# Optimization experiments

Measured on AMD Instinct MI355X. Metric: run time of the kernel, lower is better.

Reference implementation:

```python
"""Hybrid autoregressive decoder trunk of DEPTH post-norm (DeepNorm) layers.
Even layers: one combined input projection whose columns are split into
  [retention q | k | v | gate | pooling input]; mixer A = chunkwise multi-scale
  retention (4 heads), mixer B = causal multi-scale pooling (4 channel groups,
  windows 2/4/8/16); outputs concatenated -> one output projection.
Odd layers: mixer C = sliding-window (128) grouped-query attention with learned
  per-head sinks and ALiBi distance penalties, computed in banded 128-blocks.
Every layer: x <- LN(alpha*x + mixer(x)); x <- LN(alpha*x + ConvGLU-FFN(x)).
Input x: (BATCH, SEQ, D_MODEL) float32. Output: (BATCH, SEQ, D_MODEL).
"""
import jax
import jax.numpy as jnp
from jax import lax

D_MODEL = 2048
BATCH = 4
SEQ = 4096
DEPTH = 4

RET_HEAD_DIM = 256
RET_HEADS = (D_MODEL // 2) // RET_HEAD_DIM
RET_WIDTH = RET_HEADS * RET_HEAD_DIM
RET_CHUNK = 128
POOL_WINDOWS = (2, 4, 8, 16)
POOL_WIDTH = D_MODEL - RET_WIDTH
POOL_GROUP = POOL_WIDTH // len(POOL_WINDOWS)
EVEN_IN = 4 * RET_WIDTH + POOL_WIDTH
ATTN_HEAD_DIM = 64
ATTN_Q_HEADS = D_MODEL // ATTN_HEAD_DIM
ATTN_KV_HEADS = ATTN_Q_HEADS // 8
ATTN_GROUP = ATTN_Q_HEADS // ATTN_KV_HEADS
ATTN_Q_WIDTH = ATTN_Q_HEADS * ATTN_HEAD_DIM
ATTN_KV_WIDTH = ATTN_KV_HEADS * ATTN_HEAD_DIM
ODD_IN = ATTN_Q_WIDTH + 2 * ATTN_KV_WIDTH
WINDOW = 128
ATTN_BLOCK = 128
D_FF = 5632
CONV_WIDTH = 3
N_EVEN = (DEPTH + 1) // 2
N_ODD = DEPTH // 2
DEEPNORM_ALPHA = (2 * DEPTH) ** 0.25
DEEPNORM_BETA = (8 * DEPTH) ** -0.25
LN_EPS = 1e-5


def layer_norm(x, g, b):
    xf = x.astype(jnp.float32)
    mu = jnp.mean(xf, axis=-1, keepdims=True)
    var = jnp.mean(jnp.square(xf - mu), axis=-1, keepdims=True)
    return ((xf - mu) * lax.rsqrt(var + LN_EPS) * g + b).astype(x.dtype)


def head_norm(y):
    mu = jnp.mean(y, axis=-1, keepdims=True)
    var = jnp.mean(jnp.square(y - mu), axis=-1, keepdims=True)
    return (y - mu) * lax.rsqrt(var + LN_EPS)


def retention_chunkwise(q, k, v):
    B, S, H, dk = q.shape
    C = RET_CHUNK
    N = S // C
    log_gamma = jnp.log1p(-(2.0 ** (-5.0 - jnp.arange(H, dtype=jnp.float32))))
    qc = q.reshape(B, N, C, H, dk)
    kc = (k * dk ** -0.5).reshape(B, N, C, H, dk)
    vc = v.reshape(B, N, C, H, v.shape[-1])
    pos = jnp.arange(C, dtype=jnp.float32)
    diff = pos[:, None] - pos[None, :]
    decay_in = jnp.where(diff[None] >= 0,
                         jnp.exp(log_gamma[:, None, None] * jnp.maximum(diff, 0.0)[None]), 0.0)
    scores = jnp.einsum('bnihd,bnjhd->bnhij', qc, kc) * decay_in
    inner = jnp.einsum('bnhij,bnjhe->bnihe', scores, vc)
    zeta = jnp.exp(log_gamma[:, None] * (C - 1.0 - pos)[None, :])
    kv = jnp.einsum('bnjhd,hj,bnjhe->bnhde', kc, zeta, vc)
    chunk_decay = jnp.exp(log_gamma * C)[:, None, None]

    def step(state, kv_n):
        return state * chunk_decay + kv_n, state

    init = jnp.zeros((B, H, dk, vc.shape[-1]), jnp.float32)
    _, prev = lax.scan(step, init, jnp.moveaxis(kv, 1, 0))
    prev = jnp.moveaxis(prev, 0, 1)
    xi = jnp.exp(log_gamma[:, None] * (pos + 1.0)[None, :])
    cross = jnp.einsum('bnihd,bnhde,hi->bnihe', qc, prev, xi)
    return (inner + cross).reshape(B, S, H, vc.shape[-1])


def multiscale_pool(u, pool_w, pool_scale):
    B, S, _ = u.shape
    uf = u.astype(jnp.float32)
    cs = jnp.cumsum(uf, axis=1)
    t = jnp.arange(S)
    outs = []
    for gi, w in enumerate(POOL_WINDOWS):
        lo, hi = gi * POOL_GROUP, (gi + 1) * POOL_GROUP
        csg = cs[..., lo:hi]
        lagged = jnp.pad(csg, ((0, 0), (w, 0), (0, 0)))[:, :S]
        count = jnp.minimum(t + 1, w).astype(jnp.float32)[None, :, None]
        pooled = (csg - lagged) / count - uf[..., lo:hi]
        outs.append(pooled @ pool_w[gi].astype(jnp.float32))
    return (jnp.concatenate(outs, axis=-1) * pool_scale.astype(jnp.float32)).astype(u.dtype)


def retention_pool_mixer(x, w_in, pool_w, pool_scale, w_out):
    B, S, _ = x.shape
    h = x @ w_in
    q, k, v, g, u = jnp.split(h, [RET_WIDTH, 2 * RET_WIDTH, 3 * RET_WIDTH, 4 * RET_WIDTH], axis=-1)
    heads = lambda a: a.astype(jnp.float32).reshape(B, S, RET_HEADS, RET_HEAD_DIM)
    y = head_norm(retention_chunkwise(heads(q), heads(k), heads(v))).reshape(B, S, RET_WIDTH)
    y_ret = (jax.nn.silu(g.astype(jnp.float32)) * y).astype(x.dtype)
    y_pool = multiscale_pool(u, pool_w, pool_scale)
    return jnp.concatenate([y_ret, y_pool], axis=-1) @ w_out


def alibi_slopes(n):
    start = 2.0 ** (-8.0 / n)
    return start ** jnp.arange(1, n + 1, dtype=jnp.float32)


def with_prev_block(a):
    pad = [(0, 0), (1, 0)] + [(0, 0)] * (a.ndim - 2)
    prev = jnp.pad(a[:, :-1], pad)
    return jnp.concatenate([prev, a], axis=2)


def swa_sink_attention(x, w_qkv, b_qkv, sinks, w_out):
    B, S, _ = x.shape
    L = ATTN_BLOCK
    NB = S // L
    h = x @ w_qkv + b_qkv
    q, k, v = jnp.split(h, [ATTN_Q_WIDTH, ATTN_Q_WIDTH + ATTN_KV_WIDTH], axis=-1)
    q = q.reshape(B, NB, L, ATTN_KV_HEADS, ATTN_GROUP, ATTN_HEAD_DIM)
    kb = with_prev_block(k.reshape(B, NB, L, ATTN_KV_HEADS, ATTN_HEAD_DIM))
    vb = with_prev_block(v.reshape(B, NB, L, ATTN_KV_HEADS, ATTN_HEAD_DIM))
    scores = jnp.einsum('bnikgd,bnjkd->bnkgij', q, kb).astype(jnp.float32) * ATTN_HEAD_DIM ** -0.5
    i = jnp.arange(L)
    j = jnp.arange(2 * L)
    delta = L + i[:, None] - j[None, :]
    s_pos = jnp.arange(NB)[:, None] * L - L + j[None, :]
    valid = (delta >= 0)[None] & (delta < WINDOW)[None] & (s_pos >= 0)[:, None, :]
    slopes = alibi_slopes(ATTN_Q_HEADS).reshape(ATTN_KV_HEADS, ATTN_GROUP)
    bias = -slopes[:, :, None, None] * delta.astype(jnp.float32)
    scores = jnp.where(valid[None, :, None, None], scores + bias[None, None], -jnp.inf)
    sink = sinks.astype(jnp.float32).reshape(ATTN_KV_HEADS, ATTN_GROUP)[None, None, :, :, None, None]
    m = jnp.maximum(jnp.max(scores, axis=-1, keepdims=True), sink)
    p = jnp.exp(scores - m)
    probs = p / (jnp.sum(p, axis=-1, keepdims=True) + jnp.exp(sink - m))
    o = jnp.einsum('bnkgij,bnjkd->bnikgd', probs.astype(vb.dtype), vb)
    return o.reshape(B, S, ATTN_Q_WIDTH) @ w_out


def conv_glu_ffn(x, w_in, conv_w, conv_b, w_out):
    S = x.shape[1]
    h = x @ w_in
    hp = jnp.pad(h, ((0, 0), (CONV_WIDTH - 1, 0), (0, 0)))
    hc = conv_b + hp[:, 0:S] * conv_w[0]
    for kk in range(1, CONV_WIDTH):
        hc = hc + hp[:, kk:kk + S] * conv_w[kk]
    gate, val = jnp.split(hc, 2, axis=-1)
    return (jax.nn.gelu(gate, approximate=False) * val) @ w_out


def setup_inputs(seed: int = 0) -> dict:
    key = jax.random.key(seed)
    ks = jax.random.split(key, 16)

    def nrm(k, shape, scale):
        return jax.random.normal(k, shape, jnp.float32) * scale

    return {
        'x': nrm(ks[0], (BATCH, SEQ, D_MODEL), 1.0),
        'ln_gain': 1.0 + nrm(ks[1], (DEPTH, 2, D_MODEL), 0.02),
        'ln_bias': nrm(ks[2], (DEPTH, 2, D_MODEL), 0.02),
        'even_w_in': nrm(ks[3], (N_EVEN, D_MODEL, EVEN_IN), D_MODEL ** -0.5),
        'pool_w': nrm(ks[4], (N_EVEN, len(POOL_WINDOWS), POOL_GROUP, POOL_GROUP), POOL_GROUP ** -0.5),
        'pool_scale': 1.0 + nrm(ks[5], (N_EVEN, POOL_WIDTH), 0.1),
        'even_w_out': nrm(ks[6], (N_EVEN, D_MODEL, D_MODEL), DEEPNORM_BETA * D_MODEL ** -0.5),
        'attn_w_qkv': nrm(ks[7], (N_ODD, D_MODEL, ODD_IN), D_MODEL ** -0.5),
        'attn_b_qkv': nrm(ks[8], (N_ODD, ODD_IN), 0.02),
        'attn_sinks': nrm(ks[9], (N_ODD, ATTN_Q_HEADS), 0.5),
        'attn_w_out': nrm(ks[10], (N_ODD, ATTN_Q_WIDTH, D_MODEL), DEEPNORM_BETA * ATTN_Q_WIDTH ** -0.5),
        'ffn_w_in': nrm(ks[11], (DEPTH, D_MODEL, 2 * D_FF), D_MODEL ** -0.5),
        'ffn_conv_w': nrm(ks[12], (DEPTH, CONV_WIDTH, 2 * D_FF), CONV_WIDTH ** -0.5),
        'ffn_conv_b': nrm(ks[13], (DEPTH, 2 * D_FF), 0.02),
        'ffn_w_out': nrm(ks[14], (DEPTH, D_FF, D_MODEL), DEEPNORM_BETA * D_FF ** -0.5),
    }


def reference(x, ln_gain, ln_bias, even_w_in, pool_w, pool_scale, even_w_out,
              attn_w_qkv, attn_b_qkv, attn_sinks, attn_w_out,
              ffn_w_in, ffn_conv_w, ffn_conv_b, ffn_w_out):
    for layer in range(DEPTH):
        li = layer // 2
        if layer % 2 == 0:
            mix = retention_pool_mixer(x, even_w_in[li], pool_w[li], pool_scale[li], even_w_out[li])
        else:
            mix = swa_sink_attention(x, attn_w_qkv[li], attn_b_qkv[li], attn_sinks[li], attn_w_out[li])
        x = layer_norm(DEEPNORM_ALPHA * x + mix, ln_gain[layer, 0], ln_bias[layer, 0])
        ffn = conv_glu_ffn(x, ffn_w_in[layer], ffn_conv_w[layer], ffn_conv_b[layer], ffn_w_out[layer])
        x = layer_norm(DEEPNORM_ALPHA * x + ffn, ln_gain[layer, 1], ln_bias[layer, 1])
    return x
```

## Files before the change

### kernel.hip

```cpp
#include <hip/hip_runtime.h>
#include <hip/hip_cooperative_groups.h>
#include <cstdio>
#include <cstdint>
namespace cg = cooperative_groups;

#define LAS __attribute__((address_space(3)))
typedef unsigned short bf16_t;
typedef short bf16x8 __attribute__((ext_vector_type(8)));
typedef short s16x4 __attribute__((ext_vector_type(4)));
typedef float f32x4 __attribute__((ext_vector_type(4)));
typedef float f32x2 __attribute__((ext_vector_type(2)));
typedef unsigned u32x4 __attribute__((ext_vector_type(4)));
typedef unsigned u32x2 __attribute__((ext_vector_type(2)));
typedef __bf16 bf16x2_t __attribute__((ext_vector_type(2)));

constexpr int NBATCH = 4, SEQ = 4096, M = NBATCH * SEQ, D = 2048;
constexpr int EIN = 5120, OIN = 2560, FF = 5632, FF2 = 11264;
constexpr float ALPHA = 1.6817928305074290f;
constexpr float LN_EPS = 1e-5f;
constexpr float LOG2E = 1.4426950408889634f;

constexpr size_t MiB = 1u << 20;
constexpr size_t WS_EIN = 0 * MiB;
constexpr size_t WS_EOUT = 40 * MiB;
constexpr size_t WS_POOLW = 56 * MiB;
constexpr size_t WS_QKVW = 57 * MiB;
constexpr size_t WS_AOUT = 77 * MiB;
constexpr size_t WS_F1 = 93 * MiB;
constexpr size_t WS_F2 = 269 * MiB;
constexpr size_t WS_XB = 357 * MiB;
constexpr size_t WS_Y = 421 * MiB;
constexpr size_t WS_MIX = 549 * MiB;
constexpr size_t WS_BIG = 613 * MiB;
constexpr size_t WS_HF = WS_BIG;
constexpr size_t WS_ACT = WS_BIG + 352 * MiB;
constexpr size_t WS_H5 = WS_BIG;
constexpr size_t WS_QKV = WS_BIG;
constexpr size_t WS_KVT = WS_BIG + 160 * MiB;
constexpr size_t WS_PREVT = WS_BIG + 288 * MiB;
constexpr size_t WS_POOLED = WS_BIG + 352 * MiB;
constexpr size_t WS_CTL = 1141 * MiB;
constexpr size_t CTL_BYTES = 64 * 1024;
constexpr size_t WS_END = 1142 * MiB;
constexpr int MISC_OFF = 143360;

constexpr int LDS_BYTES = 147456;

__device__ __forceinline__ unsigned pk2(float lo, float hi) { f32x2 v = {lo, hi}; bf16x2_t b = __builtin_convertvector(v, bf16x2_t); return __builtin_bit_cast(unsigned, b); }
__device__ __forceinline__ float bflo(unsigned w) { return __uint_as_float(w << 16); }
__device__ __forceinline__ float bfhi(unsigned w) { return __uint_as_float(w & 0xffff0000u); }
__device__ __forceinline__ float wave_sum(float v) {
#pragma unroll
    for (int o = 1; o < 64; o <<= 1) v += __shfl_xor(v, o);
    return v;
}
typedef short v4i16_t __attribute__((ext_vector_type(4)));
__device__ __forceinline__ s16x4 vtr(const LAS unsigned char* p) { return __builtin_bit_cast(s16x4, __builtin_amdgcn_ds_read_tr16_b64_v4i16((LAS v4i16_t*)p)); }
__device__ __forceinline__ bf16x8 cat8(s16x4 lo, s16x4 hi) { return (bf16x8){lo[0], lo[1], lo[2], lo[3], hi[0], hi[1], hi[2], hi[3]}; }
__device__ __forceinline__ f32x4 mfma16(bf16x8 a, bf16x8 b, f32x4 c) { return __builtin_amdgcn_mfma_f32_16x16x32_bf16(a, b, c, 0, 0, 0); }
__device__ __forceinline__ f32x2 gelu_pk(f32x2 v) {
    const f32x2 av = __builtin_elementwise_abs(v), d = av * 0.2316418882f + 1.0f;
    f32x2 t; t.x = __builtin_amdgcn_rcpf(d.x); t.y = __builtin_amdgcn_rcpf(d.y);
    f32x2 q = t * 0.5307027145f + (-0.7265760135f); q = q * t + 0.7107068705f; q = q * t + (-0.142248368f); q = q * t + 0.127414796f; q = q * t;
    const f32x2 s = (v * v) * (-0.72134752044f);
    f32x2 e; e.x = __builtin_amdgcn_exp2f(s.x); e.y = __builtin_amdgcn_exp2f(s.y);
    const f32x2 m = v * (q * e), r = v - m;
    f32x2 o; o.x = v.x < 0.f ? m.x : r.x; o.y = v.y < 0.f ? m.y : r.y; return o;
}

namespace pg8 {
constexpr int BM = 256, BK = 64, HALF = 128, HTB = HALF * BK * 2, STAGE_BYTES = 8 * HTB, NXCD = 8, WGM = 8;
__host__ __device__ __forceinline__ int lds_byte(int r, int c) { const int st = (r >> 4) * 2 + (c >> 5), rr = r & 15, cc = c & 31, ob = rr * 64 + cc * 2; return st * 1024 + (ob ^ (((ob >> 9) & 1) << 5)); }
__host__ __device__ __forceinline__ void stage_rc(int b, int& R, int& C) { const int st = b / 1024, sb = b % 1024, swz = sb ^ (((sb >> 9) & 1) << 5); R = (st >> 1) * 16 + swz / 64; C = (st & 1) * 32 + (swz % 64) / 2; }
__host__ __device__ __forceinline__ int perm32(int rho) { const int n = rho >> 4, i = rho & 15; return 8 * (i >> 2) + 4 * n + (i & 3); }

struct Unit { int pm, pn; };
struct Gemm { const bf16_t* A; const bf16_t* Bt; int lda, ldb, K, a_pn_off; };

struct StaticOrder {
    int nM, nN, nwg, G, c;
    __device__ void init(int M_, int N_, int G_, int c_) { nM = M_ / BM; nN = N_ / BM; nwg = nM * nN; G = G_; c = c_; }
    __device__ bool next(int i, Unit& u) const {
        const long L = (long)i * G + c; if (L >= nwg) return false;
        int wgid = (int)L; { const int q = nwg / NXCD, r = nwg % NXCD, xcd = wgid % NXCD, off = wgid / NXCD; wgid = (xcd < r ? xcd * (q + 1) : r * (q + 1) + (xcd - r) * q) + off; }
        const int nig = WGM * nN, gid = wgid / nig, fm = gid * WGM, gsz = (nM - fm) < WGM ? (nM - fm) : WGM;
        u.pm = fm + ((wgid % nig) % gsz); u.pn = (wgid % nig) / gsz; return true;
    }
};

struct EpiBf16 {
    static constexpr bool PERM = true;
    bf16_t* O; int ldc; const float* bias; const float* scale; int ocol_off;
    __device__ __forceinline__ void operator()(const f32x4 (&acc)[2][2][4][2], const Unit& u, int wr, int wc, int fr, int fq) const {
        const int row0 = u.pm * BM + wr * 64 + fr; const int bcol0 = u.pn * BM + wc * 32 + 8 * fq; const int col0 = ocol_off + bcol0;
        f32x4 bv[2][2], sv[2][2];
#pragma unroll
        for (int bj = 0; bj < 2; ++bj)
#pragma unroll
            for (int n = 0; n < 2; ++n) { bv[bj][n] = bias ? *(const f32x4*)(bias + bcol0 + bj * HALF + 4 * n) : (f32x4){0.f, 0.f, 0.f, 0.f};
                                          sv[bj][n] = scale ? *(const f32x4*)(scale + bcol0 + bj * HALF + 4 * n) : (f32x4){1.f, 1.f, 1.f, 1.f}; }
#pragma unroll
        for (int ai = 0; ai < 2; ++ai)
#pragma unroll
            for (int m = 0; m < 4; ++m) { bf16_t* rowp = O + (size_t)(row0 + ai * HALF + m * 16) * ldc + col0;
#pragma unroll
                for (int bj = 0; bj < 2; ++bj) { f32x4 v0 = (acc[ai][bj][m][0] + bv[bj][0]) * sv[bj][0], v1 = (acc[ai][bj][m][1] + bv[bj][1]) * sv[bj][1];
                    u32x4 w; w.x = pk2(v0[0], v0[1]); w.y = pk2(v0[2], v0[3]); w.z = pk2(v1[0], v1[1]); w.w = pk2(v1[2], v1[3]);
                    *(u32x4*)(rowp + bj * HALF) = w; } }
    }
};
struct EpiRes {
    static constexpr bool PERM = false;
    const float* X; float* Y;
    __device__ __forceinline__ void operator()(const f32x4 (&acc)[2][2][4][2], const Unit& u, int wr, int wc, int fr, int fq) const {
        const int row0 = u.pm * BM + wr * 64 + fr, col0 = u.pn * BM + wc * 32 + 4 * fq;
#pragma unroll
        for (int ai = 0; ai < 2; ++ai)
#pragma unroll
            for (int m = 0; m < 4; ++m) { const size_t off = (size_t)(row0 + ai * HALF + m * 16) * D + col0;
#pragma unroll
                for (int bj = 0; bj < 2; ++bj)
#pragma unroll
                    for (int n = 0; n < 2; ++n) { const f32x4 xv = *(const f32x4*)(X + off + bj * HALF + n * 16); *(f32x4*)(Y + off + bj * HALF + n * 16) = xv * ALPHA + acc[ai][bj][m][n]; }
                asm volatile("" ::: "memory"); }
    }
};

__device__ __forceinline__ float dpp_ror1(float v) { return __int_as_float(__builtin_amdgcn_update_dpp(0, __float_as_int(v), 0x121, 0xf, 0xf, false)); }
__device__ __forceinline__ float dpp_ror2(float v) { return __int_as_float(__builtin_amdgcn_update_dpp(0, __float_as_int(v), 0x122, 0xf, 0xf, false)); }
struct EpiConvGlu {
    static constexpr bool PERM = true;
    bf16_t* ACT; float* HALO; const float* cw; const float* cb; LAS float* xbuf;
    __device__ __forceinline__ void operator()(const f32x4 (&acc)[2][2][4][2], const Unit& u, int wr, int wc, int fr, int fq) const {
        const int cl = 32 * wc + 8 * fq;
        if (fr >= 14) {
#pragma unroll
            for (int ai = 0; ai < 2; ++ai)
#pragma unroll
                for (int bj = 0; bj < 2; ++bj)
#pragma unroll
                    for (int n = 0; n < 2; ++n) *(LAS f32x4*)(xbuf + ((((ai * 2 + wr) * 2 + bj) * 2 + (fr - 14)) * 128 + cl + 4 * n)) = acc[ai][bj][3][n];
        }
        if (wr == 0 && fr < 2) {
#pragma unroll
            for (int bj = 0; bj < 2; ++bj)
#pragma unroll
                for (int n = 0; n < 2; ++n) *(f32x4*)(HALO + (size_t)(u.pm * 4 + fr) * FF2 + u.pn * 256 + bj * 128 + cl + 4 * n) = acc[0][bj][0][n];
        }
        if (wr == 1 && fr >= 14) {
#pragma unroll
            for (int bj = 0; bj < 2; ++bj)
#pragma unroll
                for (int n = 0; n < 2; ++n) *(f32x4*)(HALO + (size_t)(u.pm * 4 + fr - 12) * FF2 + u.pn * 256 + bj * 128 + cl + 4 * n) = acc[1][bj][3][n];
        }
        asm volatile("s_waitcnt lgkmcnt(0)" ::: "memory"); __builtin_amdgcn_s_barrier(); asm volatile("" ::: "memory");
        const int row0 = u.pm * BM + wr * 64 + fr;
#pragma unroll
        for (int n = 0; n < 2; ++n) {
            const int ch = u.pn * 128 + cl + 4 * n;
            f32x4 w[2][3], bb[2];
#pragma unroll
            for (int bj = 0; bj < 2; ++bj) { bb[bj] = *(const f32x4*)(cb + bj * FF + ch);
#pragma unroll
                for (int k = 0; k < 3; ++k) w[bj][k] = *(const f32x4*)(cw + (size_t)k * FF2 + bj * FF + ch); }
#pragma unroll
            for (int ai = 0; ai < 2; ++ai)
#pragma unroll
                for (int m = 0; m < 4; ++m) {
                    f32x4 cv[2];
#pragma unroll
                    for (int bj = 0; bj < 2; ++bj) {
                        const f32x4 cur = acc[ai][bj][m][n]; f32x4 p1, p2;
                        if (m > 0) { const f32x4 pb = acc[ai][bj][m > 0 ? m - 1 : 0][n];
#pragma unroll
                            for (int j = 0; j < 4; ++j) { const float a1 = dpp_ror1(cur[j]), a2 = dpp_ror2(cur[j]), b1 = dpp_ror1(pb[j]), b2 = dpp_ror2(pb[j]); p1[j] = fr >= 1 ? a1 : b1; p2[j] = fr >= 2 ? a2 : b2; }
                        } else {
                            f32x4 x1 = (f32x4){0.f, 0.f, 0.f, 0.f}, x2 = x1;
                            if (wr == 1 || ai == 1) { const int sai = (wr == 1) ? ai : 0, swr = (wr == 1) ? 0 : 1; const LAS float* xp = xbuf + (((sai * 2 + swr) * 2 + bj) * 2) * 128 + cl + 4 * n;
                                x1 = *(const LAS f32x4*)(xp + 128); x2 = *(const LAS f32x4*)(xp + (fr & 1) * 128); }
#pragma unroll
                            for (int j = 0; j < 4; ++j) { const float a1 = dpp_ror1(cur[j]), a2 = dpp_ror2(cur[j]); p1[j] = fr >= 1 ? a1 : x1[j]; p2[j] = fr >= 2 ? a2 : x2[j]; }
                        }
                        cv[bj] = bb[bj] + w[bj][0] * p2 + w[bj][1] * p1 + w[bj][2] * cur;
                    }
                    const f32x2 g0 = gelu_pk((f32x2){cv[0][0], cv[0][1]}), g1 = gelu_pk((f32x2){cv[0][2], cv[0][3]});
                    u32x2 o; o.x = pk2(g0.x * cv[1][0], g0.y * cv[1][1]); o.y = pk2(g1.x * cv[1][2], g1.y * cv[1][3]);
                    *(u32x2*)(ACT + (size_t)(row0 + ai * HALF + m * 16) * FF + ch) = o;
                }
        }
    }
};

template <class Epi, bool ALIGN_EPI = true>
__device__ __forceinline__ void gemm_phase(LAS unsigned char* lds, const Gemm g, const StaticOrder& S, const Epi& E) {
    int tid = threadIdx.x; asm volatile("" : "+v"(tid));
    const int wid = __builtin_amdgcn_readfirstlane(tid >> 6), lane = tid & 63, wr = wid >> 2, wc = wid & 3, fr = lane & 15, fq = lane >> 4;
    const int K = g.K, nt = K / BK;
    unsigned voffA[2], voffB[2];
#pragma unroll
    for (int i = 0; i < 2; ++i) { int R, C; stage_rc(tid * 16 + i * 8192, R, C); const int Rb = Epi::PERM ? ((R & ~31) + perm32(R & 31)) : R;
        voffA[i] = (unsigned)(R * g.lda + C) * 2u; voffB[i] = (unsigned)(Rb * g.ldb + C) * 2u; }
    const size_t kstep = (size_t)(BK * 2);
    const size_t hA = (size_t)HALF * g.lda * 2, hB = (size_t)HALF * g.ldb * 2;
    const unsigned ldsw = (unsigned)wid * 1024u;
    const int aoff = lds_byte(wr * 64 + fr, fq * 8), boff = lds_byte(wc * 32 + fr, fq * 8);
#define PG8_SA(b, h) (((b) * 2 + (h)) * HTB)
#define PG8_SB(b, h) ((4 + (b) * 2 + (h)) * HTB)
#define PG8_STAGE(bufoff, gbase, voff) do { _Pragma("unroll") for (int _i = 0; _i < 2; ++_i) \
        __builtin_amdgcn_global_load_lds((const unsigned*)((const char*)(gbase) + (voff)[_i]), (LAS unsigned*)(lds + (bufoff) + ldsw + _i * 8192), 16, 0, 0); } while (0)
#define PG8_LDA(dst, b, h) do { _Pragma("unroll") for (int m = 0; m < 4; ++m) _Pragma("unroll") for (int k = 0; k < 2; ++k) dst[m][k] = *(const LAS bf16x8*)(lds + PG8_SA(b, h) + aoff + m * 2048 + k * 1024); } while (0)
#define PG8_LDB(dst, b, h) do { _Pragma("unroll") for (int n = 0; n < 2; ++n) _Pragma("unroll") for (int k = 0; k < 2; ++k) dst[n][k] = *(const LAS bf16x8*)(lds + PG8_SB(b, h) + boff + n * 2048 + k * 1024); } while (0)
#define PG8_MMA(ai, bj, At, Bt) do { __builtin_amdgcn_s_setprio(1); _Pragma("unroll") for (int m = 0; m < 4; ++m) _Pragma("unroll") for (int n = 0; n < 2; ++n) _Pragma("unroll") for (int k = 0; k < 2; ++k) \
        acc[ai][bj][m][n] = __builtin_amdgcn_mfma_f32_16x16x32_bf16(Bt[n][k], At[m][k], acc[ai][bj][m][n], 0, 0, 0); __builtin_amdgcn_s_setprio(0); } while (0)
#define PG8_WAIT_V(n) asm volatile("s_waitcnt vmcnt(" #n ")" ::: "memory")
#define PG8_WAIT_L(n) asm volatile("s_waitcnt lgkmcnt(" #n ")" ::: "memory")
#define PG8_BAR __builtin_amdgcn_s_barrier()
#define PG8_SCHED __builtin_amdgcn_sched_barrier(0)
    Unit cur, nxt; int ui = 0;
    if (!S.next(0, cur)) return;
    f32x4 acc[2][2][4][2];
#pragma unroll
    for (int a = 0; a < 2; ++a)
#pragma unroll
        for (int b = 0; b < 2; ++b)
#pragma unroll
            for (int m = 0; m < 4; ++m)
#pragma unroll
                for (int n = 0; n < 2; ++n) acc[a][b][m][n] = (f32x4){0.f, 0.f, 0.f, 0.f};
    bf16x8 At[4][2], B0[2][2], B1[2][2];
    const char* cA = (const char*)g.A + ((size_t)cur.pm * BM * g.lda + (size_t)cur.pn * g.a_pn_off) * 2; const char* cB = (const char*)g.Bt + (size_t)cur.pn * BM * g.ldb * 2;
    PG8_STAGE(PG8_SB(0, 0), cB, voffB); PG8_STAGE(PG8_SB(0, 1), cB + hB, voffB); PG8_STAGE(PG8_SA(0, 0), cA, voffA); PG8_STAGE(PG8_SA(0, 1), cA + hA, voffA);
    if (wr == 1) PG8_BAR;
    PG8_WAIT_V(2); PG8_BAR;
    PG8_STAGE(PG8_SB(1, 0), cB + kstep, voffB); PG8_STAGE(PG8_SA(1, 0), cA + kstep, voffA); PG8_STAGE(PG8_SB(1, 1), cB + hB + kstep, voffB);
    PG8_WAIT_V(6); PG8_BAR;
    for (;;) {
        const bool has_next = S.next(ui + 1, nxt);
        const char* nA = has_next ? (const char*)g.A + ((size_t)nxt.pm * BM * g.lda + (size_t)nxt.pn * g.a_pn_off) * 2 : cA; const char* nB = has_next ? (const char*)g.Bt + (size_t)nxt.pn * BM * g.ldb * 2 : cB;
        for (int t = 0; t < nt; t += 2) {
            const bool last = (t == nt - 2);
            const char* a1 = cA + (size_t)(t + 1) * kstep;
            const char* a2 = last ? nA : cA + (size_t)(t + 2) * kstep; const char* b2 = last ? nB : cB + (size_t)(t + 2) * kstep;
            const char* a3 = a2 + kstep; const char* b3 = b2 + kstep;
            PG8_LDB(B0, 0, 0); PG8_LDB(B1, 0, 1); PG8_SCHED; PG8_LDA(At, 0, 0); PG8_STAGE(PG8_SA(1, 1), a1 + hA, voffA);
            PG8_WAIT_V(8); PG8_WAIT_L(0); PG8_BAR; PG8_MMA(0, 0, At, B0); PG8_MMA(0, 1, At, B1); PG8_BAR; PG8_SCHED;
            PG8_LDA(At, 0, 1); PG8_STAGE(PG8_SB(0, 0), b2, voffB); PG8_STAGE(PG8_SB(0, 1), b2 + hB, voffB); PG8_STAGE(PG8_SA(0, 0), a2, voffA);
            PG8_WAIT_V(8); PG8_WAIT_L(0); PG8_BAR; PG8_MMA(1, 0, At, B0); PG8_MMA(1, 1, At, B1); PG8_BAR; PG8_SCHED;
            PG8_LDB(B0, 1, 0); PG8_LDB(B1, 1, 1); PG8_SCHED; PG8_LDA(At, 1, 0); PG8_STAGE(PG8_SA(0, 1), a2 + hA, voffA);
            PG8_WAIT_V(8); PG8_WAIT_L(0); PG8_BAR; PG8_MMA(0, 0, At, B0); PG8_MMA(0, 1, At, B1); PG8_BAR; PG8_SCHED;
            PG8_LDA(At, 1, 1); PG8_STAGE(PG8_SB(1, 0), b3, voffB); PG8_STAGE(PG8_SB(1, 1), b3 + hB, voffB); PG8_STAGE(PG8_SA(1, 0), a3, voffA);
            PG8_WAIT_V(8); PG8_WAIT_L(0); PG8_BAR; PG8_MMA(1, 0, At, B0); PG8_MMA(1, 1, At, B1); PG8_BAR; PG8_SCHED;
        }
        if constexpr (ALIGN_EPI) { if (wr == 0) PG8_BAR; }
        E(acc, cur, wr, wc, fr, fq);
        if (!has_next) break;
#pragma unroll
        for (int a = 0; a < 2; ++a)
#pragma unroll
            for (int b = 0; b < 2; ++b)
#pragma unroll
                for (int m = 0; m < 4; ++m)
#pragma unroll
                    for (int n = 0; n < 2; ++n) acc[a][b][m][n] = (f32x4){0.f, 0.f, 0.f, 0.f};
        cur = nxt; cA = nA; cB = nB; ++ui;
        if constexpr (ALIGN_EPI) { if (wr == 1) PG8_BAR; }
    }
    PG8_WAIT_V(0);
    if constexpr (!ALIGN_EPI) { if (wr == 0) PG8_BAR; }
    PG8_BAR;
#undef PG8_SA
#undef PG8_SB
#undef PG8_STAGE
#undef PG8_LDA
#undef PG8_LDB
#undef PG8_MMA
#undef PG8_WAIT_V
#undef PG8_WAIT_L
#undef PG8_BAR
#undef PG8_SCHED
}
}

#define XB_TMO      128
#define XB_XCNT(j)  (256  + 64 * (j))
#define XB_XSUB(j)  (1280 + 64 * (j))
#define XB_XGEN(j)  (2304 + 64 * (j))
#define XB_TOP      3328
#define XB_TOPGEN   3392
#define XCD_BAR_WORDS 3456
#define XB_SPIN_CAP (1u << 22)
__device__ __forceinline__ unsigned xb_ld(unsigned* p)              { return __hip_atomic_load(p, __ATOMIC_RELAXED, __HIP_MEMORY_SCOPE_AGENT); }
__device__ __forceinline__ unsigned xb_add(unsigned* p, unsigned v) { return __hip_atomic_fetch_add(p, v, __ATOMIC_RELAXED, __HIP_MEMORY_SCOPE_AGENT); }
__device__ __forceinline__ unsigned xb_xcc_id() { return (unsigned)__builtin_amdgcn_s_getreg((3 << 11) | 20) & 0xFu; }
#define XB_SPIN(cond, bar) do { unsigned _sp = 0; while (cond) { __builtin_amdgcn_s_sleep(1); \
    if ((++_sp & 255u) == 0u) { if (xb_ld(&(bar)[XB_TMO])) break; if (_sp > XB_SPIN_CAP) { atomicAdd(&(bar)[XB_TMO], 1u); break; } } } } while (0)
struct XcdBarrier { unsigned* bar; unsigned x; volatile LAS unsigned* st; };
__device__ __forceinline__ XcdBarrier xcd_barrier_post(unsigned* bar, volatile LAS unsigned* st) {
    XcdBarrier b; b.bar = bar; b.x = xb_xcc_id(); b.st = st;
    if (threadIdx.x == 0) (void)xb_add(&bar[XB_XCNT(b.x)], 1u);
    return b;
}
__device__ __forceinline__ void xcd_barrier_complete(unsigned* bar, unsigned x, unsigned& nloc, unsigned& nx) {
    const unsigned G = gridDim.x * gridDim.y * gridDim.z;
    unsigned sum, cnt, mine, sp = 0u;
    for (;;) {
        sum = 0u; cnt = 0u; mine = 0u;
#pragma unroll
        for (unsigned j = 0; j < 16; ++j) { const unsigned c = xb_ld(&bar[XB_XCNT(j)]); sum += c; cnt += (c > 0u) ? 1u : 0u; mine = (j == x) ? c : mine; }
        if (sum == G) break;
        __builtin_amdgcn_s_sleep(1);
        if ((++sp & 255u) == 0u) { if (xb_ld(&bar[XB_TMO])) break; if (sp > XB_SPIN_CAP) { atomicAdd(&bar[XB_TMO], 1u); break; } }
    }
    nloc = mine > 0u ? mine : 1u; nx = cnt > 0u ? cnt : 1u;
}
__device__ __forceinline__ void xcd_barrier(const XcdBarrier& b) {
    asm volatile("s_waitcnt vmcnt(0)" ::: "memory");
    __syncthreads();
    if (threadIdx.x == 0) {
        unsigned* bar = b.bar;
        __builtin_amdgcn_s_waitcnt(0);
        unsigned nloc = b.st[0], nx = b.st[1];
        if (nloc == 0u) { xcd_barrier_complete(bar, b.x, nloc, nx); b.st[0] = nloc; b.st[1] = nx; }
        const unsigned old = xb_add(&bar[XB_XSUB(b.x)], 1u);
        const unsigned gen = old / nloc;
        if (old + 1u == (gen + 1u) * nloc) {
            __builtin_amdgcn_fence(__ATOMIC_RELEASE, "agent");
            asm volatile("s_waitcnt vmcnt(0)" ::: "memory");
            const unsigned og = xb_add(&bar[XB_TOP], 1u);
            const unsigned tg = og / nx;
            if (og + 1u == (tg + 1u) * nx) xb_add(&bar[XB_TOPGEN], 1u);
            else XB_SPIN(xb_ld(&bar[XB_TOPGEN]) == tg, bar);
            __builtin_amdgcn_fence(__ATOMIC_ACQUIRE, "agent");
            xb_add(&bar[XB_XGEN(b.x)], 1u);
            asm volatile("s_waitcnt vmcnt(0)" ::: "memory");
        } else {
            XB_SPIN(xb_ld(&bar[XB_XGEN(b.x)]) == gen, bar);
            __builtin_amdgcn_fence(__ATOMIC_ACQUIRE, "agent");
// ... 201 lines not shown
    const Frame F = relaunder(F0);
    for (int it = F.bid * 512 + F.tid; it < 16 * 16384; it += F.G * 512) {
        const int bh = it >> 14, e4 = it & 16383, b = bh >> 2, h = bh & 3; const float cd = __builtin_amdgcn_exp2f(ret_lg2(h) * 128.0f);
        f32x4 st = (f32x4){0.f, 0.f, 0.f, 0.f};
#pragma unroll 4
        for (int n = 0; n < 31; ++n) { const size_t u = (size_t)((b * 32 + n) * 4 + h);
            st = st * cd + *(const f32x4*)(KVT + u * 65536 + (size_t)e4 * 4);
            u32x2 o; o.x = pk2(st[0], st[1]); o.y = pk2(st[2], st[3]); *(u32x2*)(PREVT + (u + 4) * 65536 + (size_t)e4 * 4) = o; }
    }
}
__device__ __forceinline__ void ret_out_phase(const Frame& F0, const bf16_t* H5, const bf16_t* PREVT, bf16_t* MIX) {
    const Frame F = relaunder(F0);
    LAS unsigned char* Kt = F.lds; LAS unsigned char* Vt = F.lds + 128 * RRS;
    const int lane = F.lane, r = lane & 15, g4 = lane >> 4, qq = r >> 2, pp = r & 3, w = F.wave;
    for (int u = F.bid; u < 512; u += F.G) {
        const int h = u & 3, n = (u >> 2) & 31, b = u >> 7, tok0 = b * SEQ + n * 128; const float lg2 = ret_lg2(h);
        for (int c = F.tid; c < 128 * 32; c += 512) { const int row = c >> 5, ch = c & 31; const bf16_t* src = H5 + (size_t)(tok0 + row) * EIN + 1024 + h * 256 + ch * 8;
            *(LAS u32x4*)(Kt + row * RRS + ch * 16) = *(const u32x4*)src; *(LAS u32x4*)(Vt + row * RRS + ch * 16) = *(const u32x4*)(src + 1024); }
        const int i = 16 * w + r;
        bf16x8 Qf[8];
        { const bf16_t* qp = H5 + (size_t)(tok0 + i) * EIN + h * 256 + 8 * g4;
#pragma unroll
          for (int kk = 0; kk < 8; ++kk) Qf[kk] = *(const bf16x8*)(qp + 32 * kk); }
        __syncthreads();
        u32x2 P[8];
#pragma unroll
        for (int tj = 0; tj < 8; ++tj) {
            P[tj] = (u32x2){0u, 0u};
            if (tj <= w) { f32x4 acc = (f32x4){0.f, 0.f, 0.f, 0.f}; const LAS unsigned char* kp = Kt + (16 * tj + r) * RRS + 16 * g4;
#pragma unroll
                for (int kk = 0; kk < 8; ++kk) acc = mfma16(*(const LAS bf16x8*)(kp + 64 * kk), Qf[kk], acc);
                float pv[4];
#pragma unroll
                for (int jj = 0; jj < 4; ++jj) { const int j = 16 * tj + 4 * g4 + jj; pv[jj] = (i >= j) ? acc[jj] * 0.0625f * __builtin_amdgcn_exp2f(lg2 * (float)(i - j)) : 0.f; }
                P[tj].x = pk2(pv[0], pv[1]); P[tj].y = pk2(pv[2], pv[3]); }
        }
        __syncthreads();
        f32x4 acc[16];
#pragma unroll
        for (int te = 0; te < 16; ++te) acc[te] = (f32x4){0.f, 0.f, 0.f, 0.f};
        if (n > 0) {
#pragma unroll
            for (int half = 0; half < 2; ++half) {
                for (int c = F.tid; c < 128 * 32; c += 512) { const int row = c >> 5, ch = c & 31;
                    *(LAS u32x4*)(Kt + row * RRS + ch * 16) = *(const u32x4*)(PREVT + (size_t)u * 65536 + (size_t)(128 * half + row) * 256 + ch * 8); }
                __syncthreads();
#pragma unroll
                for (int te = 0; te < 8; ++te) { const LAS unsigned char* pq = Kt + (16 * te + r) * RRS + 16 * g4;
#pragma unroll
                    for (int kk = 0; kk < 8; ++kk) acc[8 * half + te] = mfma16(*(const LAS bf16x8*)(pq + 64 * kk), Qf[kk], acc[8 * half + te]);
                    asm volatile("" : "+v"(acc[8 * half + te])); }
                __syncthreads();
            }
            const float xi = __builtin_amdgcn_exp2f(lg2 * (float)(i + 1));
#pragma unroll
            for (int te = 0; te < 16; ++te) acc[te] = acc[te] * xi;
        }
#pragma unroll
        for (int pr = 0; pr < 4; ++pr) {
            if (2 * pr <= w) { const u32x4 bw = (u32x4){P[2 * pr].x, P[2 * pr].y, P[2 * pr + 1].x, P[2 * pr + 1].y}; const bf16x8 bfrag = __builtin_bit_cast(bf16x8, bw);
                const LAS unsigned char* v0 = Vt + (32 * pr + 4 * g4 + qq) * RRS + 8 * pp;
#pragma unroll
                for (int te = 0; te < 16; ++te) { acc[te] = mfma16(cat8(vtr(v0 + 32 * te), vtr(v0 + 16 * RRS + 32 * te)), bfrag, acc[te]); if ((te & 3) == 3) asm volatile("" : "+v"(acc[te])); } }
        }
        float s = 0.f;
#pragma unroll
        for (int te = 0; te < 16; ++te) s += (acc[te][0] + acc[te][1]) + (acc[te][2] + acc[te][3]);
        s += __shfl_xor(s, 16); s += __shfl_xor(s, 32);
        const float mean = s * (1.f / 256.f); float s2 = 0.f;
#pragma unroll
        for (int te = 0; te < 16; ++te) { acc[te] = acc[te] - mean; s2 += (acc[te][0] * acc[te][0] + acc[te][1] * acc[te][1]) + (acc[te][2] * acc[te][2] + acc[te][3] * acc[te][3]); }
        s2 += __shfl_xor(s2, 16); s2 += __shfl_xor(s2, 32);
        const float rstd = 1.0f / sqrtf(s2 * (1.f / 256.f) + LN_EPS);
        const bf16_t* gp = H5 + (size_t)(tok0 + i) * EIN + 3072 + h * 256 + 4 * g4; bf16_t* op = MIX + (size_t)(tok0 + i) * D + h * 256 + 4 * g4;
#pragma unroll
        for (int te = 0; te < 16; ++te) { const u32x2 gw = *(const u32x2*)(gp + 16 * te); float gv[4] = {bflo(gw.x), bfhi(gw.x), bflo(gw.y), bfhi(gw.y)}; float ov[4];
#pragma unroll
            for (int jj = 0; jj < 4; ++jj) { const float sg = gv[jj] / (1.0f + __builtin_amdgcn_exp2f(-gv[jj] * LOG2E)); ov[jj] = sg * acc[te][jj] * rstd; }
            u32x2 o; o.x = pk2(ov[0], ov[1]); o.y = pk2(ov[2], ov[3]); *(u32x2*)(op + 16 * te) = o; }
        __syncthreads();
    }
}

__global__ void __launch_bounds__(512, 2) fwd_megakernel(Args args) {
    extern __shared__ __attribute__((aligned(16))) unsigned char lds_raw[];
    cg::grid_group grid = cg::this_grid();
    Frame F; F.lds = (LAS unsigned char*)lds_raw; F.tid = threadIdx.x; F.lane = F.tid & 63; F.wave = __builtin_amdgcn_readfirstlane(F.tid >> 6); F.G = gridDim.x; F.bid = blockIdx.x;
    unsigned char* ws = args.ws;
    bf16_t* XB = (bf16_t*)(ws + WS_XB); float* Y = (float*)(ws + WS_Y); bf16_t* MIX = (bf16_t*)(ws + WS_MIX);
    float* HALO = (float*)(ws + WS_HF); bf16_t* ACT = (bf16_t*)(ws + WS_ACT); bf16_t* H5 = (bf16_t*)(ws + WS_H5); bf16_t* QKV = (bf16_t*)(ws + WS_QKV);
    float* KVT = (float*)(ws + WS_KVT); bf16_t* PREVT = (bf16_t*)(ws + WS_PREVT); bf16_t* POOLED = (bf16_t*)(ws + WS_POOLED);
    float* XF = args.out;

    for (int u = F.tid; u < (LDS_BYTES - MISC_OFF) / 4; u += 512) ((LAS unsigned*)(F.lds + MISC_OFF))[u] = 0u;
    __syncthreads();
    const XcdBarrier bar = xcd_barrier_post((unsigned*)(ws + WS_CTL), (volatile LAS unsigned*)(F.lds + MISC_OFF));
#define GRID_BAR() xcd_barrier(bar)

    p0_prologue(F, args);
    grid.sync();

    for (int layer = 0; layer < 4; ++layer) {
        const int li = layer >> 1;
        const float* xres = (layer == 0) ? args.in[0] : XF;
        if ((layer & 1) == 0) {
            {
                pg8::Gemm g{XB, (const bf16_t*)(ws + WS_EIN) + (size_t)li * EIN * D, D, D, D, 0}; pg8::StaticOrder S; S.init(M, EIN, F.G, F.bid);
                pg8::EpiBf16 E{H5, EIN, nullptr, nullptr, 0};
                pg8::gemm_phase<pg8::EpiBf16, true>(F.lds, g, S, E);
            }
            GRID_BAR();
            ret_kv_phase(F, H5, KVT);
            pooled_phase(F, H5, POOLED);
            GRID_BAR();
            ret_scan_phase(F, KVT, PREVT);
            {
                pg8::Gemm g{POOLED, (const bf16_t*)(ws + WS_POOLW) + (size_t)li * 1024 * 256, 1024, 256, 256, 256}; pg8::StaticOrder S; S.init(M, 1024, F.G, F.bid);
                pg8::EpiBf16 E{MIX, D, nullptr, args.in[5] + (size_t)li * 1024, 1024};
                pg8::gemm_phase<pg8::EpiBf16, true>(F.lds, g, S, E);
            }
            GRID_BAR();
            ret_out_phase(F, H5, PREVT, MIX);
            GRID_BAR();
            {
                pg8::Gemm g{MIX, (const bf16_t*)(ws + WS_EOUT) + (size_t)li * D * D, D, D, D, 0}; pg8::StaticOrder S; S.init(M, D, F.G, F.bid);
                pg8::EpiRes E{xres, Y};
                pg8::gemm_phase<pg8::EpiRes, true>(F.lds, g, S, E);
            }
        } else {
            {
                pg8::Gemm g{XB, (const bf16_t*)(ws + WS_QKVW) + (size_t)li * OIN * D, D, D, D, 0}; pg8::StaticOrder S; S.init(M, OIN, F.G, F.bid);
                pg8::EpiBf16 E{QKV, OIN, args.in[8] + (size_t)li * OIN, nullptr, 0};
                pg8::gemm_phase<pg8::EpiBf16, true>(F.lds, g, S, E);
            }
            GRID_BAR();
            attn_phase(F, QKV, args.in[9] + li * 32, MIX);
            GRID_BAR();
            {
                pg8::Gemm g{MIX, (const bf16_t*)(ws + WS_AOUT) + (size_t)li * D * D, D, D, D, 0}; pg8::StaticOrder S; S.init(M, D, F.G, F.bid);
                pg8::EpiRes E{xres, Y};
                pg8::gemm_phase<pg8::EpiRes, true>(F.lds, g, S, E);
            }
        }
        GRID_BAR();
        ln_phase(F, Y, args.in[1] + (size_t)(layer * 2 + 0) * D, args.in[2] + (size_t)(layer * 2 + 0) * D, XF, XB);
        GRID_BAR();
        {
            pg8::Gemm g{XB, (const bf16_t*)(ws + WS_F1) + (size_t)layer * FF2 * D, D, D, D, 0}; pg8::StaticOrder S; S.init(M, FF2, F.G, F.bid);
            pg8::EpiConvGlu E{ACT, HALO, args.in[12] + (size_t)layer * 3 * FF2, args.in[13] + (size_t)layer * FF2, (LAS float*)(F.lds + 131072)};
            pg8::gemm_phase<pg8::EpiConvGlu, true>(F.lds, g, S, E);
        }
        GRID_BAR();
        conv_fixup_phase(F, HALO, args.in[12] + (size_t)layer * 3 * FF2, args.in[13] + (size_t)layer * FF2, ACT);
        GRID_BAR();
        {
            pg8::Gemm g{ACT, (const bf16_t*)(ws + WS_F2) + (size_t)layer * D * FF, FF, FF, FF, 0}; pg8::StaticOrder S; S.init(M, D, F.G, F.bid);
            pg8::EpiRes E{XF, Y};
            pg8::gemm_phase<pg8::EpiRes, true>(F.lds, g, S, E);
        }
        GRID_BAR();
        ln_phase(F, Y, args.in[1] + (size_t)(layer * 2 + 1) * D, args.in[2] + (size_t)(layer * 2 + 1) * D, XF, XB);
        GRID_BAR();
    }
}

extern "C" void kernel_launch(void* const* d_in, const int* in_sizes, int n_in, void* d_out, int out_size, void* d_ws, size_t ws_size, hipStream_t stream) {
    static int grid = 0;
    if (grid == 0) {
        if (n_in != 15 || out_size != M * D || ws_size < WS_END) { fprintf(stderr, "kernel_launch: unexpected problem: n_in %d out %d ws %zu (need %zu)\n", n_in, out_size, ws_size, (size_t)WS_END); grid = -1; return; }
        int dev = 0, cus = 0, per_cu = 0;
        hipGetDevice(&dev); hipDeviceGetAttribute(&cus, hipDeviceAttributeMultiprocessorCount, dev);
        if (hipFuncSetAttribute((const void*)fwd_megakernel, hipFuncAttributeMaxDynamicSharedMemorySize, LDS_BYTES) != hipSuccess) { fprintf(stderr, "kernel_launch: hipFuncSetAttribute failed\n"); grid = -1; return; }
        if (hipOccupancyMaxActiveBlocksPerMultiprocessor(&per_cu, (const void*)fwd_megakernel, 512, LDS_BYTES) != hipSuccess || per_cu < 1) { fprintf(stderr, "kernel_launch: occupancy query says %d\n", per_cu); per_cu = 1; }
        (void)hipGetLastError();
        grid = cus;
    }
    if (grid < 0) return;
    Args a{};
    for (int i = 0; i < 15; ++i) a.in[i] = (const float*)d_in[i];
    a.out = (float*)d_out; a.ws = (unsigned char*)d_ws;
    if (hipMemsetAsync((char*)d_ws + WS_CTL, 0, CTL_BYTES, stream) != hipSuccess) { fprintf(stderr, "kernel_launch: memset failed\n"); return; }
    void* kargs[] = {&a};
    hipError_t e = hipLaunchCooperativeKernel((const void*)fwd_megakernel, dim3(grid), dim3(512), kargs, LDS_BYTES, stream);
    if (e != hipSuccess) fprintf(stderr, "kernel_launch: cooperative launch failed: %s (grid %d)\n", hipGetErrorString(e), grid);
}
```

Before: 7.060 ms.

## Fuse residual-add and LayerNorm into output GEMM epilogues via cross-workgroup row stats

The residual-add-plus-LayerNorm step after the mixer and FFN output projections moves into the GEMM epilogue. A panel schedule places all eight column tiles of a row panel on concurrently running workgroups. Each tile computes per-row partial mean and M2, publishes them through global atomic slots, and spin-waits on a per-panel counter before normalizing and writing XF and XB directly. This removes the separate ln_phase, one grid barrier and the Y round-trip per sublayer. It depends on exactly 256 co-resident workgroups and adds spin-wait stalls, with a fallback to the old path for other grid sizes.

After: 6.742 ms. 1.05x faster.

```diff
diff --git a/kernel.hip b/kernel.hip
--- a/kernel.hip
+++ b/kernel.hip
@@ -40,8 +40,10 @@
 constexpr size_t WS_PREVT = WS_BIG + 288 * MiB;
 constexpr size_t WS_POOLED = WS_BIG + 352 * MiB;
 constexpr size_t WS_CTL = 1141 * MiB;
-constexpr size_t CTL_BYTES = 64 * 1024;
-constexpr size_t WS_END = 1142 * MiB;
+constexpr size_t CTL_BYTES = 256 * 1024;
+constexpr int CW_LN = 4096;
+constexpr size_t WS_XCH = 1142 * MiB;
+constexpr size_t WS_END = 1150 * MiB;
 constexpr int MISC_OFF = 143360;
 
 constexpr int LDS_BYTES = 147456;
@@ -91,7 +93,7 @@
 struct EpiBf16 {
     static constexpr bool PERM = true;
     bf16_t* O; int ldc; const float* bias; const float* scale; int ocol_off;
-    __device__ __forceinline__ void operator()(const f32x4 (&acc)[2][2][4][2], const Unit& u, int wr, int wc, int fr, int fq) const {
+    __device__ __forceinline__ void operator()(f32x4 (&acc)[2][2][4][2], const Unit& u, int wr, int wc, int fr, int fq, int wid, int lane) const {
         const int row0 = u.pm * BM + wr * 64 + fr; const int bcol0 = u.pn * BM + wc * 32 + 8 * fq; const int col0 = ocol_off + bcol0;
         f32x4 bv[2][2], sv[2][2];
 #pragma unroll
@@ -112,7 +114,7 @@
 struct EpiRes {
     static constexpr bool PERM = false;
     const float* X; float* Y;
-    __device__ __forceinline__ void operator()(const f32x4 (&acc)[2][2][4][2], const Unit& u, int wr, int wc, int fr, int fq) const {
+    __device__ __forceinline__ void operator()(f32x4 (&acc)[2][2][4][2], const Unit& u, int wr, int wc, int fr, int fq, int wid, int lane) const {
         const int row0 = u.pm * BM + wr * 64 + fr, col0 = u.pn * BM + wc * 32 + 4 * fq;
 #pragma unroll
         for (int ai = 0; ai < 2; ++ai)
@@ -131,7 +133,7 @@
 struct EpiConvGlu {
     static constexpr bool PERM = true;
     bf16_t* ACT; float* HALO; const float* cw; const float* cb; LAS float* xbuf;
-    __device__ __forceinline__ void operator()(const f32x4 (&acc)[2][2][4][2], const Unit& u, int wr, int wc, int fr, int fq) const {
+    __device__ __forceinline__ void operator()(f32x4 (&acc)[2][2][4][2], const Unit& u, int wr, int wc, int fr, int fq, int wid, int lane) const {
         const int cl = 32 * wc + 8 * fq;
         if (fr >= 14) {
 #pragma unroll
@@ -191,8 +193,82 @@
     }
 };
 
-template <class Epi, bool ALIGN_EPI = true>
-__device__ __forceinline__ void gemm_phase(LAS unsigned char* lds, const Gemm g, const StaticOrder& S, const Epi& E) {
+struct PanelOrder {
+    int c;
+    __device__ bool next(int i, Unit& u) const { if (i >= 2) return false; const int x = c & 7, j = c >> 3; u.pm = 32 * i + 4 * x + (j & 3); u.pn = j >> 2; return true; }
+};
+struct EpiResLn {
+    static constexpr bool PERM = false;
+    const float* X; float* XF; bf16_t* XB; const float* g; const float* b; unsigned long long* slots; unsigned* cnt; LAS unsigned char* tl;
+    __device__ __forceinline__ void operator()(f32x4 (&acc)[2][2][4][2], const Unit& u, int wr, int wc, int fr, int fq, int wid, int lane) const {
+        LAS f32x2* P = (LAS f32x2*)tl; LAS f32x2* S = (LAS f32x2*)(tl + 8192);
+        const int row0 = u.pm * BM + wr * 64 + fr, col0 = u.pn * BM + wc * 32 + 4 * fq;
+#pragma unroll
+        for (int ai = 0; ai < 2; ++ai)
+#pragma unroll
+            for (int m = 0; m < 4; ++m) { const size_t off = (size_t)(row0 + ai * HALF + m * 16) * D + col0;
+#pragma unroll
+                for (int bj = 0; bj < 2; ++bj)
+#pragma unroll
+                    for (int n = 0; n < 2; ++n) { const f32x4 xv = *(const f32x4*)(X + off + bj * HALF + n * 16); acc[ai][bj][m][n] = xv * ALPHA + acc[ai][bj][m][n]; }
+                asm volatile("" : "+v"(acc[ai][0][m][0]), "+v"(acc[ai][0][m][1]), "+v"(acc[ai][1][m][0]), "+v"(acc[ai][1][m][1]));
+                float s = 0.f;
+#pragma unroll
+                for (int bj = 0; bj < 2; ++bj)
+#pragma unroll
+                    for (int n = 0; n < 2; ++n) { const f32x4 x = acc[ai][bj][m][n]; s += (x[0] + x[1]) + (x[2] + x[3]); }
+                s += __shfl_xor(s, 16); s += __shfl_xor(s, 32);
+                const float mw = s * (1.0f / 64.0f); float q = 0.f;
+#pragma unroll
+                for (int bj = 0; bj < 2; ++bj)
+#pragma unroll
+                    for (int n = 0; n < 2; ++n) { const f32x4 d = acc[ai][bj][m][n] - mw; q += (d[0] * d[0] + d[1] * d[1]) + (d[2] * d[2] + d[3] * d[3]); }
+                q += __shfl_xor(q, 16); q += __shfl_xor(q, 32);
+                if (fq == 0) P[(ai * HALF + wr * 64 + m * 16 + fr) * 4 + wc] = (f32x2){mw, q};
+            }
+        asm volatile("s_waitcnt lgkmcnt(0)" ::: "memory"); __builtin_amdgcn_s_barrier(); asm volatile("" ::: "memory");
+        const int row = wid * 32 + (lane & 31);
+        unsigned long long* slot = slots + ((size_t)(u.pm * BM + row) * 8);
+        if (lane < 32) {
+            const f32x2 a = P[row * 4 + 0], b4 = P[row * 4 + 1], c = P[row * 4 + 2], d = P[row * 4 + 3];
+            const float mt = (a.x + b4.x + c.x + d.x) * 0.25f;
+            const float da = a.x - mt, db = b4.x - mt, dc = c.x - mt, dd = d.x - mt;
+            const float m2 = (a.y + b4.y) + (c.y + d.y) + 64.0f * ((da * da + db * db) + (dc * dc + dd * dd));
+            __hip_atomic_store(slot + u.pn, ((unsigned long long)__float_as_uint(m2) << 32) | __float_as_uint(mt), __ATOMIC_RELAXED, __HIP_MEMORY_SCOPE_AGENT);
+        }
+        asm volatile("s_waitcnt vmcnt(0)" ::: "memory");
+        unsigned* cw = cnt + 64 * u.pm;
+        if (lane == 0) __hip_atomic_fetch_add(cw, 1u, __ATOMIC_RELAXED, __HIP_MEMORY_SCOPE_AGENT);
+        if (wid == 0) {
+            unsigned sp = 0;
+            while ((unsigned)__builtin_amdgcn_readfirstlane(__hip_atomic_load(cw, __ATOMIC_RELAXED, __HIP_MEMORY_SCOPE_AGENT)) < 64u) { __builtin_amdgcn_s_sleep(1); if (++sp > (1u << 24)) break; }
+            __builtin_amdgcn_fence(__ATOMIC_ACQUIRE, "agent");
+        }
+        asm volatile("s_waitcnt vmcnt(0) lgkmcnt(0)" ::: "memory"); __builtin_amdgcn_s_barrier(); asm volatile("" ::: "memory");
+        if (lane < 32) {
+            float mt[8], m2[8]; float ms = 0.f;
+#pragma unroll
+            for (int t = 0; t < 8; ++t) { const unsigned long long w = __hip_atomic_load(slot + t, __ATOMIC_RELAXED, __HIP_MEMORY_SCOPE_AGENT); mt[t] = __uint_as_float((unsigned)w); m2[t] = __uint_as_float((unsigned)(w >> 32)); ms += mt[t]; }
+            const float mean = ms * 0.125f; float q = 0.f;
+#pragma unroll
+            for (int t = 0; t < 8; ++t) { const float dm = mt[t] - mean; q += m2[t] + 256.0f * dm * dm; }
+            S[row] = (f32x2){mean, 1.0f / sqrtf(q * (1.0f / 2048.0f) + LN_EPS)};
+        }
+        asm volatile("s_waitcnt lgkmcnt(0)" ::: "memory"); __builtin_amdgcn_s_barrier(); asm volatile("" ::: "memory");
+#pragma unroll
+        for (int bj = 0; bj < 2; ++bj)
+#pragma unroll
+            for (int n = 0; n < 2; ++n) { const f32x4 gg = *(const f32x4*)(g + col0 + bj * HALF + n * 16), bb = *(const f32x4*)(b + col0 + bj * HALF + n * 16);
+#pragma unroll
+                for (int ai = 0; ai < 2; ++ai)
+#pragma unroll
+                    for (int m = 0; m < 4; ++m) { const int r = ai * HALF + wr * 64 + m * 16 + fr; const f32x2 sr = S[r]; const size_t off = (size_t)(u.pm * BM + r) * D + col0 + bj * HALF + n * 16;
+                        const f32x4 o = (acc[ai][bj][m][n] - sr.x) * sr.y * gg + bb; *(f32x4*)(XF + off) = o; u32x2 w; w.x = pk2(o[0], o[1]); w.y = pk2(o[2], o[3]); *(u32x2*)(XB + off) = w; } }
+    }
+};
+
+template <class Epi, class Sched, bool ALIGN_EPI = true>
+__device__ __forceinline__ void gemm_phase(LAS unsigned char* lds, const Gemm g, const Sched& S, const Epi& E) {
     int tid = threadIdx.x; asm volatile("" : "+v"(tid));
     const int wid = __builtin_amdgcn_readfirstlane(tid >> 6), lane = tid & 63, wr = wid >> 2, wc = wid & 3, fr = lane & 15, fq = lane >> 4;
     const int K = g.K, nt = K / BK;
@@ -252,7 +328,7 @@
             PG8_WAIT_V(8); PG8_WAIT_L(0); PG8_BAR; PG8_MMA(1, 0, At, B0); PG8_MMA(1, 1, At, B1); PG8_BAR; PG8_SCHED;
         }
         if constexpr (ALIGN_EPI) { if (wr == 0) PG8_BAR; }
-        E(acc, cur, wr, wc, fr, fq);
+        E(acc, cur, wr, wc, fr, fq, wid, lane);
         if (!has_next) break;
 #pragma unroll
         for (int a = 0; a < 2; ++a)
@@ -620,6 +696,24 @@
     }
 }
 
+__device__ __forceinline__ void gemm_res_ln(const Frame& F, const XcdBarrier& bar, const bf16_t* A, const bf16_t* Bt, int K, const float* xres, float* Y, float* XF, bf16_t* XB,
+                                            const float* g, const float* b, unsigned char* ws, int inst) {
+    pg8::Gemm gm{A, Bt, K, K, K, 0};
+    if (F.G == 256) {
+        pg8::PanelOrder S{F.bid};
+        pg8::EpiResLn E{xres, XF, XB, g, b, (unsigned long long*)(ws + WS_XCH) + (size_t)inst * 131072, (unsigned*)(ws + WS_CTL) + CW_LN + inst * 4096, F.lds + 131072};
+        pg8::gemm_phase<pg8::EpiResLn, pg8::PanelOrder, true>(F.lds, gm, S, E);
+        xcd_barrier(bar);
+    } else {
+        pg8::StaticOrder S; S.init(M, D, F.G, F.bid);
+        pg8::EpiRes E{xres, Y};
+        pg8::gemm_phase<pg8::EpiRes, pg8::StaticOrder, true>(F.lds, gm, S, E);
+        xcd_barrier(bar);
+        ln_phase(F, Y, g, b, XF, XB);
+        xcd_barrier(bar);
+    }
+}
+
 __global__ void __launch_bounds__(512, 2) fwd_megakernel(Args args) {
     extern __shared__ __attribute__((aligned(16))) unsigned char lds_raw[];
     cg::grid_group grid = cg::this_grid();
@@ -645,7 +739,7 @@
             {
                 pg8::Gemm g{XB, (const bf16_t*)(ws + WS_EIN) + (size_t)li * EIN * D, D, D, D, 0}; pg8::StaticOrder S; S.init(M, EIN, F.G, F.bid);
                 pg8::EpiBf16 E{H5, EIN, nullptr, nullptr, 0};
-                pg8::gemm_phase<pg8::EpiBf16, true>(F.lds, g, S, E);
+                pg8::gemm_phase<pg8::EpiBf16, pg8::StaticOrder, true>(F.lds, g, S, E);
             }
             GRID_BAR();
             ret_kv_phase(F, H5, KVT);
@@ -655,50 +749,33 @@
             {
                 pg8::Gemm g{POOLED, (const bf16_t*)(ws + WS_POOLW) + (size_t)li * 1024 * 256, 1024, 256, 256, 256}; pg8::StaticOrder S; S.init(M, 1024, F.G, F.bid);
                 pg8::EpiBf16 E{MIX, D, nullptr, args.in[5] + (size_t)li * 1024, 1024};
-                pg8::gemm_phase<pg8::EpiBf16, true>(F.lds, g, S, E);
+                pg8::gemm_phase<pg8::EpiBf16, pg8::StaticOrder, true>(F.lds, g, S, E);
             }
             GRID_BAR();
             ret_out_phase(F, H5, PREVT, MIX);
             GRID_BAR();
-            {
-                pg8::Gemm g{MIX, (const bf16_t*)(ws + WS_EOUT) + (size_t)li * D * D, D, D, D, 0}; pg8::StaticOrder S; S.init(M, D, F.G, F.bid);
-                pg8::EpiRes E{xres, Y};
-                pg8::gemm_phase<pg8::EpiRes, true>(F.lds, g, S, E);
-            }
         } else {
             {
                 pg8::Gemm g{XB, (const bf16_t*)(ws + WS_QKVW) + (size_t)li * OIN * D, D, D, D, 0}; pg8::StaticOrder S; S.init(M, OIN, F.G, F.bid);
                 pg8::EpiBf16 E{QKV, OIN, args.in[8] + (size_t)li * OIN, nullptr, 0};
-                pg8::gemm_phase<pg8::EpiBf16, true>(F.lds, g, S, E);
+                pg8::gemm_phase<pg8::EpiBf16, pg8::StaticOrder, true>(F.lds, g, S, E);
             }
             GRID_BAR();
             attn_phase(F, QKV, args.in[9] + li * 32, MIX);
             GRID_BAR();
-            {
-                pg8::Gemm g{MIX, (const bf16_t*)(ws + WS_AOUT) + (size_t)li * D * D, D, D, D, 0}; pg8::StaticOrder S; S.init(M, D, F.G, F.bid);
-                pg8::EpiRes E{xres, Y};
-                pg8::gemm_phase<pg8::EpiRes, true>(F.lds, g, S, E);
-            }
-        }
-        GRID_BAR();
-        ln_phase(F, Y, args.in[1] + (size_t)(layer * 2 + 0) * D, args.in[2] + (size_t)(layer * 2 + 0) * D, XF, XB);
-        GRID_BAR();
+        }
+        gemm_res_ln(F, bar, MIX, ((layer & 1) == 0) ? (const bf16_t*)(ws + WS_EOUT) + (size_t)li * D * D : (const bf16_t*)(ws + WS_AOUT) + (size_t)li * D * D, D, xres, Y, XF, XB,
+                    args.in[1] + (size_t)(layer * 2 + 0) * D, args.in[2] + (size_t)(layer * 2 + 0) * D, ws, layer * 2 + 0);
         {
             pg8::Gemm g{XB, (const bf16_t*)(ws + WS_F1) + (size_t)layer * FF2 * D, D, D, D, 0}; pg8::StaticOrder S; S.init(M, FF2, F.G, F.bid);
             pg8::EpiConvGlu E{ACT, HALO, args.in[12] + (size_t)layer * 3 * FF2, args.in[13] + (size_t)layer * FF2, (LAS float*)(F.lds + 131072)};
-            pg8::gemm_phase<pg8::EpiConvGlu, true>(F.lds, g, S, E);
+            pg8::gemm_phase<pg8::EpiConvGlu, pg8::StaticOrder, true>(F.lds, g, S, E);
         }
         GRID_BAR();
         conv_fixup_phase(F, HALO, args.in[12] + (size_t)layer * 3 * FF2, args.in[13] + (size_t)layer * FF2, ACT);
         GRID_BAR();
-        {
-            pg8::Gemm g{ACT, (const bf16_t*)(ws + WS_F2) + (size_t)layer * D * FF, FF, FF, FF, 0}; pg8::StaticOrder S; S.init(M, D, F.G, F.bid);
-            pg8::EpiRes E{XF, Y};
-            pg8::gemm_phase<pg8::EpiRes, true>(F.lds, g, S, E);
-        }
-        GRID_BAR();
-        ln_phase(F, Y, args.in[1] + (size_t)(layer * 2 + 1) * D, args.in[2] + (size_t)(layer * 2 + 1) * D, XF, XB);
-        GRID_BAR();
+        gemm_res_ln(F, bar, ACT, (const bf16_t*)(ws + WS_F2) + (size_t)layer * D * FF, FF, XF, Y, XF, XB,
+                    args.in[1] + (size_t)(layer * 2 + 1) * D, args.in[2] + (size_t)(layer * 2 + 1) * D, ws, layer * 2 + 1);
     }
 }
 
```
